# Performance work log

Hardware: AMD Instinct MI355X
Metric: run time of the kernel (lower is better)

## Reference

```python
"""Hybrid bidirectional encoder layer (parallel gated branches + product-key expert retrieval).

Inputs:
  x_prompt (BATCH, SEQ, D_MODEL), x_sample (DEC_BATCH, DEC_SEQ, D_MODEL), plus per-layer weights
  with a leading DEPTH axis (shared by both request groups).
Outputs:
  (y_prompt (BATCH, SEQ, D_MODEL), y_sample (DEC_BATCH, DEC_SEQ, D_MODEL)).

Per layer:
  h = RMSNorm(x); one combined projection h @ w_in -> [q | k | v | glu_a | glu_b | gates]
  branch A: Conformer conv module (GLU -> centred depthwise conv(31) -> LayerNorm -> swish -> pointwise to D_MODEL)
  branch B: dilated sliding-window attention, 3 head groups with (window, dilation) = (128,1),(512,4),(2048,16),
            partial rotary on the first quarter of each head dim; groups combined per head slot by softmax-denominator weights,
            then projected to D_MODEL
  merged = sigmoid(gate_B) * attn + sigmoid(gate_A) * conv; x = x + merged @ w_out
  x = x + PEER(RMSNorm(x))
Final RMSNorm.
"""
import jax, jax.numpy as jnp
from jax import lax
import numpy as np

D_MODEL = 1024
BATCH = 8
SEQ = 8192
DEPTH = 1
DEC_BATCH = 16
DEC_SEQ = 4096

HEAD_DIM = 64
N_GROUPS = 3
HEADS_PER_GROUP = 4
ATTN_WIDTH = N_GROUPS * HEADS_PER_GROUP * HEAD_DIM
ATTN_OUT_WIDTH = HEADS_PER_GROUP * HEAD_DIM
WINDOWS = (128, 512, 2048)
DILATIONS = (1, 4, 16)
ROT_DIM = HEAD_DIM // 4
ROPE_THETA = 500000.0
Q_BLOCK = 128
NEG_INF = -1e30
CONV_WIDTH = 512
CONV_KERNEL = 31
N_BRANCHES = 2
IN_COLS = 3 * ATTN_WIDTH + 2 * CONV_WIDTH + N_BRANCHES * D_MODEL
PEER_HEADS = 8
N_SUBKEYS = 128
N_EXPERTS = N_SUBKEYS * N_SUBKEYS
PEER_KEY_DIM = 256
PEER_TOPK = 16
TOKEN_BLOCK = 128
EPS = 1e-6


def rms_norm(x, g):
    xf = x.astype(jnp.float32)
    y = xf * lax.rsqrt(jnp.mean(xf * xf, axis=-1, keepdims=True) + EPS)
    return (y * g.astype(jnp.float32)).astype(x.dtype)


def partial_rotary(x, pos):
    half = ROT_DIM // 2
    inv = ROPE_THETA ** (-jnp.arange(half, dtype=jnp.float32) * 2.0 / ROT_DIM)
    ang = pos.astype(jnp.float32)[:, None] * inv[None, :]
    cos = jnp.cos(ang)[None, :, None, None, :]
    sin = jnp.sin(ang)[None, :, None, None, :]
    xf = x.astype(jnp.float32)
    x1 = xf[..., :half]
    x2 = xf[..., half:ROT_DIM]
    out = jnp.concatenate([x1 * cos - x2 * sin, x1 * sin + x2 * cos, xf[..., ROT_DIM:]], axis=-1)
    return out.astype(x.dtype)


def dilation_offsets():
    return np.stack([d * np.arange(-(w // (2 * d)), w // (2 * d) + 1)
                     for w, d in zip(WINDOWS, DILATIONS)]).astype(np.int32)


def dilated_attention(q, k, v):
    B, S = q.shape[0], q.shape[1]
    offs = jnp.asarray(dilation_offsets())
    scale = HEAD_DIM ** -0.5
    gather = jax.vmap(lambda t, ix: jnp.take(t, ix, axis=1), in_axes=(2, 0), out_axes=2)

    def block(i):
        start = i * Q_BLOCK
        pos = start + jnp.arange(Q_BLOCK, dtype=jnp.int32)
        idx = pos[None, :, None] + offs[:, None, :]
        valid = (idx >= 0) & (idx < S)
        idxc = jnp.clip(idx, 0, S - 1)
        qb = lax.dynamic_slice_in_dim(q, start, Q_BLOCK, axis=1)
        kb = gather(k, idxc)
        vb = gather(v, idxc)
        s = jnp.einsum('bqghd,bqgjhd->bqghj', qb, kb).astype(jnp.float32) * scale
        mask = jnp.transpose(valid, (1, 0, 2))[None, :, :, None, :]
        s = jnp.where(mask, s, NEG_INF)
        m = jnp.max(s, axis=-1, keepdims=True)
        p = jnp.exp(s - m)
        den = jnp.sum(p, axis=-1)
        o = jnp.einsum('bqghj,bqgjhd->bqghd', p.astype(vb.dtype), vb).astype(jnp.float32) / den[..., None]
        lse = m[..., 0] + jnp.log(den)
        w = jax.nn.softmax(lse, axis=2)
        out = jnp.sum(w[..., None] * o, axis=2)
        return out.astype(q.dtype)

    out = lax.map(block, jnp.arange(S // Q_BLOCK))
    return jnp.transpose(out, (1, 0, 2, 3, 4)).reshape(B, S, ATTN_OUT_WIDTH)


def conv_module(a, b, dw_w, dw_b, ln_g, ln_b, pw_w, pw_b):
    u = a * jax.nn.sigmoid(b)
    u = lax.conv_general_dilated(
        u, dw_w[:, None, :].astype(u.dtype), window_strides=(1,),
        padding=[(CONV_KERNEL // 2, CONV_KERNEL // 2)],
        dimension_numbers=('NWC', 'WIO', 'NWC'),
        feature_group_count=CONV_WIDTH) + dw_b
    uf = u.astype(jnp.float32)
    mu = jnp.mean(uf, axis=-1, keepdims=True)
    var = jnp.mean(jnp.square(uf - mu), axis=-1, keepdims=True)
    un = ((uf - mu) * lax.rsqrt(var + EPS) * ln_g.astype(jnp.float32) + ln_b.astype(jnp.float32)).astype(u.dtype)
    return jax.nn.silu(un) @ pw_w + pw_b


def peer(x, wq, keys, u, v):
    shape = x.shape
    t = x.reshape(-1, D_MODEL)
    n_blocks = t.shape[0] // TOKEN_BLOCK

    def block(xb):
        q = (xb @ wq).reshape(TOKEN_BLOCK, PEER_HEADS, 2, PEER_KEY_DIM // 2)
        s = jnp.einsum('thcd,hckd->thck', q, keys).astype(jnp.float32)
        s_top, i_top = lax.top_k(s, PEER_TOPK)
        cand = (s_top[:, :, 0, :, None] + s_top[:, :, 1, None, :]).reshape(TOKEN_BLOCK, PEER_HEADS, PEER_TOPK * PEER_TOPK)
        cand_id = (i_top[:, :, 0, :, None] * N_SUBKEYS + i_top[:, :, 1, None, :]).reshape(TOKEN_BLOCK, PEER_HEADS, PEER_TOPK * PEER_TOPK)
        best, sel = lax.top_k(cand, PEER_TOPK)
        ids = jnp.take_along_axis(cand_id, sel, axis=-1)
        g = jax.nn.softmax(best, axis=-1)
        u_sel = u[ids]
        v_sel = v[ids]
        act = jax.nn.gelu(jnp.einsum('td,thkd->thk', xb, u_sel).astype(jnp.float32), approximate=False)
        return jnp.einsum('thk,thkd->td', (g * act).astype(xb.dtype), v_sel)

    out = lax.map(block, t.reshape(n_blocks, TOKEN_BLOCK, D_MODEL))
    return out.reshape(shape)


def encoder_layer(x, norm1_g, w_in, b_gate, w_attn_up, conv_dw_w, conv_dw_b, conv_ln_g, conv_ln_b,
                  conv_pw_w, conv_pw_b, w_out, norm2_g, peer_wq, peer_keys, peer_u, peer_v):
    B, S, _ = x.shape
    h = rms_norm(x, norm1_g)
    proj = h @ w_in
    cuts = np.cumsum([ATTN_WIDTH, ATTN_WIDTH, ATTN_WIDTH, CONV_WIDTH, CONV_WIDTH]).tolist()
    q, k, vv, glu_a, glu_b, gates = jnp.split(proj, cuts, axis=-1)
    hs = (B, S, N_GROUPS, HEADS_PER_GROUP, HEAD_DIM)
    pos = jnp.arange(S, dtype=jnp.int32)
    q = partial_rotary(q.reshape(hs), pos)
    k = partial_rotary(k.reshape(hs), pos)
    attn = dilated_attention(q, k, vv.reshape(hs)) @ w_attn_up
    conv = conv_module(glu_a, glu_b, conv_dw_w, conv_dw_b, conv_ln_g, conv_ln_b, conv_pw_w, conv_pw_b)
    g = jax.nn.sigmoid((gates + b_gate).astype(jnp.float32)).astype(x.dtype).reshape(B, S, N_BRANCHES, D_MODEL)
    mixed = g[:, :, 0, :] * attn + g[:, :, 1, :] * conv
    x = x + mixed @ w_out
    x = x + peer(rms_norm(x, norm2_g), peer_wq, peer_keys, peer_u, peer_v)
    return x


def setup_inputs(seed: int = 0) -> dict:
    key = jax.random.key(seed)
    ks = jax.random.split(key, 20)
    f32 = jnp.float32
    nrm = lambda k, shape, s: jax.random.normal(k, shape, f32) * s
    L = DEPTH
    return {
        "x_prompt": nrm(ks[0], (BATCH, SEQ, D_MODEL), 1.0),
        "x_sample": nrm(ks[1], (DEC_BATCH, DEC_SEQ, D_MODEL), 1.0),
        "norm1_g": 1.0 + nrm(ks[2], (L, D_MODEL), 0.02),
        "w_in": nrm(ks[3], (L, D_MODEL, IN_COLS), D_MODEL ** -0.5),
        "b_gate": nrm(ks[4], (L, N_BRANCHES * D_MODEL), 0.02),
        "w_attn_up": nrm(ks[5], (L, ATTN_OUT_WIDTH, D_MODEL), ATTN_OUT_WIDTH ** -0.5),
        "conv_dw_w": nrm(ks[6], (L, CONV_KERNEL, CONV_WIDTH), CONV_KERNEL ** -0.5),
        "conv_dw_b": nrm(ks[7], (L, CONV_WIDTH), 0.02),
        "conv_ln_g": 1.0 + nrm(ks[8], (L, CONV_WIDTH), 0.02),
        "conv_ln_b": nrm(ks[9], (L, CONV_WIDTH), 0.02),
        "conv_pw_w": nrm(ks[10], (L, CONV_WIDTH, D_MODEL), CONV_WIDTH ** -0.5),
        "conv_pw_b": nrm(ks[11], (L, D_MODEL), 0.02),
        "w_out": nrm(ks[12], (L, D_MODEL, D_MODEL), D_MODEL ** -0.5),
        "norm2_g": 1.0 + nrm(ks[13], (L, D_MODEL), 0.02),
        "peer_wq": nrm(ks[14], (L, D_MODEL, PEER_HEADS * PEER_KEY_DIM), D_MODEL ** -0.5),
        "peer_keys": nrm(ks[15], (L, PEER_HEADS, 2, N_SUBKEYS, PEER_KEY_DIM // 2), (PEER_KEY_DIM // 2) ** -0.5),
        "peer_u": nrm(ks[16], (L, N_EXPERTS, D_MODEL), D_MODEL ** -0.5),
        "peer_v": nrm(ks[17], (L, N_EXPERTS, D_MODEL), (PEER_HEADS * PEER_TOPK) ** -0.5),
        "final_g": 1.0 + nrm(ks[18], (D_MODEL,), 0.02),
    }


def reference(x_prompt, x_sample, norm1_g, w_in, b_gate, w_attn_up, conv_dw_w, conv_dw_b, conv_ln_g,
              conv_ln_b, conv_pw_w, conv_pw_b, w_out, norm2_g, peer_wq, peer_keys, peer_u, peer_v, final_g):
    hp = x_prompt
    hsmp = x_sample
    for l in range(DEPTH):
        args = (norm1_g[l], w_in[l], b_gate[l], w_attn_up[l], conv_dw_w[l], conv_dw_b[l], conv_ln_g[l],
                conv_ln_b[l], conv_pw_w[l], conv_pw_b[l], w_out[l], norm2_g[l], peer_wq[l], peer_keys[l],
                peer_u[l], peer_v[l])
        hp = encoder_layer(hp, *args)
        hsmp = encoder_layer(hsmp, *args)
    y_prompt = rms_norm(hp, final_g)
    y_sample = rms_norm(hsmp, final_g)
    return (y_prompt, y_sample)
```

## Files before the change

kernel.hip:

```cpp
#include <hip/hip_runtime.h>
#include <hip/hip_cooperative_groups.h>
#include <cstdio>
#include <cmath>
#include <cstring>
namespace cg = cooperative_groups;

#define DI __device__ __forceinline__
typedef unsigned short bf16_t;
typedef short bf16x8 __attribute__((ext_vector_type(8)));
typedef short s16x4 __attribute__((ext_vector_type(4)));
typedef float f32x16 __attribute__((ext_vector_type(16)));
typedef __bf16 bf16v2 __attribute__((ext_vector_type(2)));
typedef float f32v2 __attribute__((ext_vector_type(2)));
typedef unsigned u32x4 __attribute__((ext_vector_type(4)));
typedef unsigned u32x2 __attribute__((ext_vector_type(2)));
#define SB_() __builtin_amdgcn_sched_barrier(0)
#define MFMA(a, b, c) __builtin_amdgcn_mfma_f32_32x32x16_bf16((a), (b), (c), 0, 0, 0)

constexpr int T_TOK = 131072;
constexpr int DM = 1024;
constexpr int NPANEL = T_TOK / 128;
constexpr int IN_COLS = 5376;
constexpr int N_EXP = 16384;

constexpr size_t OFF_WIN = 0;
constexpr size_t OFF_WUP = OFF_WIN + (size_t)5376 * 1024 * 2;
constexpr size_t OFF_PW = OFF_WUP + (size_t)1024 * 256 * 2;
constexpr size_t OFF_WOUT = OFF_PW + (size_t)1024 * 512 * 2;
constexpr size_t OFF_WQ = OFF_WOUT + (size_t)1024 * 1024 * 2;
constexpr size_t OFF_KEYS = OFF_WQ + (size_t)2048 * 1024 * 2;
constexpr size_t OFF_UB = OFF_KEYS + (size_t)16 * 128 * 128 * 2;
constexpr size_t OFF_VB = OFF_UB + (size_t)N_EXP * 1024 * 2;
constexpr size_t OFF_ROT = OFF_VB + (size_t)N_EXP * 1024 * 2;
constexpr size_t OFF_H = OFF_ROT + (size_t)8192 * 16 * 4;
constexpr size_t OFF_V = OFF_H + (size_t)T_TOK * 1024 * 2;
constexpr size_t OFF_CA = OFF_V + (size_t)T_TOK * 1024 * 2;
constexpr size_t OFF_AOP = OFF_CA + (size_t)T_TOK * 512 * 2;
constexpr size_t OFF_LSE = OFF_AOP + (size_t)T_TOK * 768 * 2;
constexpr size_t OFF_QP = OFF_LSE + (size_t)T_TOK * 12 * 4;
constexpr size_t OFF_CB = OFF_QP + (size_t)512 * 65536;
constexpr size_t WS_NEED = OFF_CB + (size_t)T_TOK * 128 * 4;
constexpr size_t OOFF_Q = 0;
constexpr size_t OOFF_K = (size_t)T_TOK * 768 * 2;
constexpr size_t OOFF_U = (size_t)T_TOK * 768 * 4;

#ifndef PSTEPS
#define PSTEPS 31
#endif
constexpr int SMEM_BYTES = 128 * 132 * 4 + 8192;
constexpr int LDT = 72;
constexpr int LDC = 132;

struct Params {
  const float *x_prompt, *x_sample, *norm1_g, *w_in, *b_gate, *w_attn_up, *conv_dw_w, *conv_dw_b, *conv_ln_g,
      *conv_ln_b, *conv_pw_w, *conv_pw_b, *w_out, *norm2_g, *peer_wq, *peer_keys, *peer_u, *peer_v, *final_g;
  float* out;
  char* ws;
  float if0, if1, if2, if3, if4, if5, if6, if7;
  int phase_lo, phase_hi;
};

DI unsigned pack_bf16(float a, float b) {
  f32v2 v = {a, b};
  return __builtin_bit_cast(unsigned, __builtin_convertvector(v, bf16v2));
}
DI float bf_lo(unsigned u) { return __uint_as_float(u << 16); }
DI float bf_hi(unsigned u) { return __uint_as_float(u & 0xffff0000u); }
DI int crow(int i, int h) { return (i & 3) + 8 * (i >> 2) + 4 * h; }
DI float sigmoidf_(float x) { return 1.0f / (1.0f + __expf(-x)); }
DI const float* xrow_ptr(const Params& p, int t) {
  return t < 65536 ? p.x_prompt + (size_t)t * DM : p.x_sample + (size_t)(t - 65536) * DM;
}
DI float wave_sum(float v) {
#pragma unroll
  for (int o = 32; o >= 1; o >>= 1) v += __shfl_xor(v, o);
  return v;
}
DI unsigned ord_key(float s) {
  unsigned u = __float_as_uint(s);
  return (u & 0x80000000u) ? ~u : (u | 0x80000000u);
}
DI float ord_dec(unsigned k) {
  unsigned b = (k & 0x80000000u) ? (k & 0x7fffffffu) : ~k;
  return __uint_as_float(b);
}
DI int win_colmap(int np) {
  if (np < 2304 || np >= 3328) return np;
  int t = (np - 2304) >> 7, r = (np - 2304) & 127;
  return r < 64 ? 2304 + 64 * t + r : 2816 + 64 * t + (r - 64);
}

DI void gemm_ldg(const bf16_t* ga, const bf16_t* gb, int lda, int ldb, int koff, u32x4 (&ra)[4], u32x4 (&rb)[4]) {
#pragma unroll
  for (int i = 0; i < 4; ++i) {
    ra[i] = *(const u32x4*)(ga + (size_t)(32 * i) * lda + koff);
    rb[i] = *(const u32x4*)(gb + (size_t)(32 * i) * ldb + koff);
  }
}
DI void gemm_sts(bf16_t* dA, bf16_t* dB, int r0, int c0, const u32x4 (&ra)[4], const u32x4 (&rb)[4]) {
#pragma unroll
  for (int i = 0; i < 4; ++i) {
    *(u32x4*)(dA + (r0 + 32 * i) * LDT + c0 * 8) = ra[i];
    *(u32x4*)(dB + (r0 + 32 * i) * LDT + c0 * 8) = rb[i];
  }
}
DI void gemm_mma(const bf16_t* a_, const bf16_t* b_, f32x16 (&acc)[2][2]) {
#pragma unroll
  for (int kk = 0; kk < 4; ++kk) {
    bf16x8 a0 = *(const bf16x8*)(a_ + kk * 16);
    bf16x8 a1 = *(const bf16x8*)(a_ + 32 * LDT + kk * 16);
    bf16x8 b0 = *(const bf16x8*)(b_ + kk * 16);
    bf16x8 b1 = *(const bf16x8*)(b_ + 32 * LDT + kk * 16);
    acc[0][0] = MFMA(a0, b0, acc[0][0]);
    acc[0][1] = MFMA(a0, b1, acc[0][1]);
    acc[1][0] = MFMA(a1, b0, acc[1][0]);
    acc[1][1] = MFMA(a1, b1, acc[1][1]);
  }
}
DI void gemm_tile(const bf16_t* __restrict__ A, int lda, const bf16_t* __restrict__ B, int ldb, int K,
                  f32x16 (&acc)[2][2], char* smem) {
  const int tid = threadIdx.x, lane = tid & 63, w = tid >> 6, wm = w >> 1, wn = w & 1;
  bf16_t* sA = (bf16_t*)smem;
  bf16_t* sB = sA + 2 * 128 * LDT;
  const int r0 = tid >> 3, c0 = tid & 7;
  const bf16_t* ga = A + (size_t)r0 * lda + c0 * 8;
  const bf16_t* gb = B + (size_t)r0 * ldb + c0 * 8;
  const int aoff = (wm * 64 + (lane & 31)) * LDT + (lane >> 5) * 8;
  const int boff = (wn * 64 + (lane & 31)) * LDT + (lane >> 5) * 8;
  u32x4 ra0[4], rb0[4], ra1[4], rb1[4];
  gemm_ldg(ga, gb, lda, ldb, 0, ra0, rb0);
  gemm_ldg(ga, gb, lda, ldb, 64, ra1, rb1);
  __syncthreads();
  gemm_sts(sA, sB, r0, c0, ra0, rb0);
  __syncthreads();
  const int nk = K >> 6;
#pragma unroll 1
  for (int kt = 0; kt < nk; kt += 2) {
    if (kt + 2 < nk) gemm_ldg(ga, gb, lda, ldb, (kt + 2) * 64, ra0, rb0);
    gemm_mma(sA + aoff, sB + boff, acc);
    gemm_sts(sA + 128 * LDT, sB + 128 * LDT, r0, c0, ra1, rb1);
    __syncthreads();
    if (kt + 3 < nk) gemm_ldg(ga, gb, lda, ldb, (kt + 3) * 64, ra1, rb1);
    gemm_mma(sA + 128 * LDT + aoff, sB + 128 * LDT + boff, acc);
    if (kt + 2 < nk) gemm_sts(sA, sB, r0, c0, ra0, rb0);
    __syncthreads();
  }
}
DI void gemm_tile_s(const bf16_t* __restrict__ A, int lda, const bf16_t* __restrict__ B, int ldb, int K,
                    f32x16 (&acc)[2][2], char* smem) {
  const int tid = threadIdx.x, lane = tid & 63, w = tid >> 6, wm = w >> 1, wn = w & 1;
  bf16_t* sA = (bf16_t*)smem;
  bf16_t* sB = sA + 2 * 128 * LDT;
  const int r0 = tid >> 3, c0 = tid & 7;
  const bf16_t* ga = A + (size_t)r0 * lda + c0 * 8;
  const bf16_t* gb = B + (size_t)r0 * ldb + c0 * 8;
  const int aoff = (wm * 64 + (lane & 31)) * LDT + (lane >> 5) * 8;
  const int boff = (wn * 64 + (lane & 31)) * LDT + (lane >> 5) * 8;
  u32x4 ra[4], rb[4];
  gemm_ldg(ga, gb, lda, ldb, 0, ra, rb);
  __syncthreads();
  gemm_sts(sA, sB, r0, c0, ra, rb);
  __syncthreads();
  const int nk = K >> 6;
#pragma unroll 1
  for (int kt = 0; kt < nk; ++kt) {
    const int cur = kt & 1;
    if (kt + 1 < nk) gemm_ldg(ga, gb, lda, ldb, (kt + 1) * 64, ra, rb);
    gemm_mma(sA + cur * 128 * LDT + aoff, sB + cur * 128 * LDT + boff, acc);
    if (kt + 1 < nk) gemm_sts(sA + (cur ^ 1) * 128 * LDT, sB + (cur ^ 1) * 128 * LDT, r0, c0, ra, rb);
    __syncthreads();
  }
}
DI void zero_acc(f32x16 (&acc)[2][2]) {
#pragma unroll
  for (int a = 0; a < 2; ++a)
#pragma unroll
    for (int b = 0; b < 2; ++b)
#pragma unroll
      for (int i = 0; i < 16; ++i) acc[a][b][i] = 0.f;
}
DI void acc_to_lds(const f32x16 (&acc)[2][2], float* sC) {
  const int tid = threadIdx.x, lane = tid & 63, w = tid >> 6, wm = w >> 1, wn = w & 1, h = lane >> 5;
#pragma unroll
  for (int mi = 0; mi < 2; ++mi)
#pragma unroll
    for (int ni = 0; ni < 2; ++ni)
#pragma unroll
      for (int i = 0; i < 16; ++i)
        sC[(wm * 64 + mi * 32 + crow(i, h)) * LDC + wn * 64 + ni * 32 + (lane & 31)] = acc[mi][ni][i];
  __syncthreads();
}
DI void ld8(const float* s, float (&v)[8]) {
  float4 a = *(const float4*)s, b = *(const float4*)(s + 4);
  v[0] = a.x; v[1] = a.y; v[2] = a.z; v[3] = a.w; v[4] = b.x; v[5] = b.y; v[6] = b.z; v[7] = b.w;
}
DI u32x4 pack8(const float (&v)[8]) {
  u32x4 o;
  o.x = pack_bf16(v[0], v[1]); o.y = pack_bf16(v[2], v[3]); o.z = pack_bf16(v[4], v[5]); o.w = pack_bf16(v[6], v[7]);
  return o;
}

DI void transpose_tile(const float* __restrict__ src, int N, bf16_t* __restrict__ dst, int K, int k0, int n0,
                       bool is_win, float* sT) {
  const int tid = threadIdx.x;
  __syncthreads();
#pragma unroll 4
  for (int i = 0; i < 16; ++i) {
    int k = i * 4 + (tid >> 6), nn = tid & 63;
    int np = n0 + nn;
    int col = is_win ? win_colmap(np) : np;
    sT[k * 65 + nn] = src[(size_t)(k0 + k) * N + col];
  }
  __syncthreads();
#pragma unroll 4
  for (int i = 0; i < 16; ++i) {
    int nn = i * 4 + (tid >> 6), k = tid & 63;
    float v = sT[k * 65 + nn];
    dst[(size_t)(n0 + nn) * K + k0 + k] = (bf16_t)(pack_bf16(v, 0.f) & 0xffff);
  }
}
DI void convert_flat(const float* __restrict__ src, bf16_t* __restrict__ dst, size_t n4) {
  for (size_t i = (size_t)blockIdx.x * 256 + threadIdx.x; i < n4; i += (size_t)gridDim.x * 256) {
    float4 v = ((const float4*)src)[i];
    u32x2 o; o.x = pack_bf16(v.x, v.y); o.y = pack_bf16(v.z, v.w);
    ((u32x2*)dst)[i] = o;
  }
}
constexpr float U_SCALE = 64.0f, V_SCALE = 32.0f;
DI unsigned pk4_fp8(float a, float b, float c, float d) {
  int r = 0;
  r = __builtin_amdgcn_cvt_pk_fp8_f32(a, b, r, false);
  r = __builtin_amdgcn_cvt_pk_fp8_f32(c, d, r, true);
  return (unsigned)r;
}
DI void convert_fp8(const float* __restrict__ src, u32x4* __restrict__ dst, size_t n16, float sc) {
  for (size_t i = (size_t)blockIdx.x * 256 + threadIdx.x; i < n16; i += (size_t)gridDim.x * 256) {
    const float4* s4 = (const float4*)src + i * 4;
    float4 a = s4[0], b = s4[1], c = s4[2], d = s4[3];
    u32x4 o;
    o.x = pk4_fp8(a.x * sc, a.y * sc, a.z * sc, a.w * sc);
    o.y = pk4_fp8(b.x * sc, b.y * sc, b.z * sc, b.w * sc);
    o.z = pk4_fp8(c.x * sc, c.y * sc, c.z * sc, c.w * sc);
    o.w = pk4_fp8(d.x * sc, d.y * sc, d.z * sc, d.w * sc);
    dst[i] = o;
  }
}
DI void phase_prep(const Params& p, char* smem) {
  const int tid = threadIdx.x;
  float* sT = (float*)smem;
  for (int tile = blockIdx.x; tile < 2304; tile += gridDim.x) {
    int tl = tile;
    if (tl < 1344) { transpose_tile(p.w_in, IN_COLS, (bf16_t*)(p.ws + OFF_WIN), 1024, (tl / 84) * 64, (tl % 84) * 64, true, sT); continue; }
    tl -= 1344;
    if (tl < 512) { transpose_tile(p.peer_wq, 2048, (bf16_t*)(p.ws + OFF_WQ), 1024, (tl / 32) * 64, (tl % 32) * 64, false, sT); continue; }
    tl -= 512;
    if (tl < 256) { transpose_tile(p.w_out, 1024, (bf16_t*)(p.ws + OFF_WOUT), 1024, (tl / 16) * 64, (tl % 16) * 64, false, sT); continue; }
    tl -= 256;
    if (tl < 128) { transpose_tile(p.conv_pw_w, 1024, (bf16_t*)(p.ws + OFF_PW), 512, (tl / 16) * 64, (tl % 16) * 64, false, sT); continue; }
    tl -= 128;
    transpose_tile(p.w_attn_up, 1024, (bf16_t*)(p.ws + OFF_WUP), 256, (tl / 16) * 64, (tl % 16) * 64, false, sT);
  }
  convert_flat(p.peer_keys, (bf16_t*)(p.ws + OFF_KEYS), (size_t)16 * 128 * 128 / 4);
  convert_fp8(p.peer_u, (u32x4*)(p.ws + OFF_UB), (size_t)N_EXP * 1024 / 16, U_SCALE);
  convert_fp8(p.peer_v, (u32x4*)(p.ws + OFF_VB), (size_t)N_EXP * 1024 / 16, V_SCALE);
  float* rot = (float*)(p.ws + OFF_ROT);
  for (int i = blockIdx.x * 256 + tid; i < 8192 * 8; i += gridDim.x * 256) {
    int pos = i >> 3, j = i & 7;
    float fr = j == 0 ? p.if0 : j == 1 ? p.if1 : j == 2 ? p.if2 : j == 3 ? p.if3 : j == 4 ? p.if4 : j == 5 ? p.if5 : j == 6 ? p.if6 : p.if7;
    float ang = (float)pos * fr;
    double a = (double)ang;
    double kq = rint(a * 0.15915494309189535);
    float r = (float)(a - kq * 6.283185307179586);
    rot[pos * 16 + j] = cosf(r);
    rot[pos * 16 + 8 + j] = sinf(r);
  }
  bf16_t* H = (bf16_t*)(p.ws + OFF_H);
  const int lane = tid & 63;
  for (int t = blockIdx.x * 4 + (tid >> 6); t < T_TOK; t += gridDim.x * 4) {
    const float* xr = xrow_ptr(p, t);
    float4 v[4];
    float ss = 0.f;
#pragma unroll
    for (int i = 0; i < 4; ++i) {
      v[i] = *(const float4*)(xr + i * 256 + lane * 4);
      ss += v[i].x * v[i].x + v[i].y * v[i].y + v[i].z * v[i].z + v[i].w * v[i].w;
    }
    ss = wave_sum(ss);
    float rstd = rsqrtf(ss * (1.0f / 1024.0f) + 1e-6f);
#pragma unroll
    for (int i = 0; i < 4; ++i) {
      float4 g = *(const float4*)(p.norm1_g + i * 256 + lane * 4);
      u32x2 o;
      o.x = pack_bf16(v[i].x * rstd * g.x, v[i].y * rstd * g.y);
      o.y = pack_bf16(v[i].z * rstd * g.z, v[i].w * rstd * g.w);
      *(u32x2*)(H + (size_t)t * 1024 + i * 256 + lane * 4) = o;
    }
  }
}

DI void phase_inproj(const Params& p, char* smem) {
  const int tid = threadIdx.x;
  const bf16_t* H = (const bf16_t*)(p.ws + OFF_H);
  const bf16_t* Win = (const bf16_t*)(p.ws + OFF_WIN);
  const float* rot = (const float*)(p.ws + OFF_ROT);
  bf16_t* Q = (bf16_t*)((char*)p.out + OOFF_Q);
  bf16_t* Kb = (bf16_t*)((char*)p.out + OOFF_K);
  bf16_t* U = (bf16_t*)((char*)p.out + OOFF_U);
  bf16_t* V = (bf16_t*)(p.ws + OFF_V);
  float* sC = (float*)smem;
  const int xcd = blockIdx.x & 7, slot = blockIdx.x >> 3, nslots = gridDim.x >> 3;
  for (int g = slot; g < 128 * 26; g += nslots) {
    const int pc = g / (8 * 26), rr_ = g - pc * 8 * 26;
    const int nt = rr_ >> 3, panel = xcd * 128 + pc * 8 + (rr_ & 7);
    const bf16_t* Ap = H + (size_t)panel * 128 * 1024;
    {
      f32x16 acc[2][2];
      zero_acc(acc);
      gemm_tile(Ap, 1024, Win + (size_t)nt * 128 * 1024, 1024, 1024, acc, smem);
      float* srot = (float*)(smem + 128 * LDC * 4);
      if (nt < 12) {
        const int t0p = panel * 128;
        const int pos0 = t0p < 65536 ? (t0p & 8191) : (t0p & 4095);
        const float4* rs4 = (const float4*)(rot + pos0 * 16) + tid * 2;
        float4 r0 = rs4[0], r1 = rs4[1];
        ((float4*)srot)[tid * 2] = r0; ((float4*)srot)[tid * 2 + 1] = r1;
      }
      acc_to_lds(acc, sC);
      const int c8 = tid & 15;
#pragma unroll 2
      for (int i = 0; i < 8; ++i) {
        const int row = i * 16 + (tid >> 4);
        const int t = panel * 128 + row;
        float v[8];
        ld8(sC + row * LDC + c8 * 8, v);
        if (nt < 12) {
          const int hc = c8 & 7;
          float pv[8];
#pragma unroll
          for (int j = 0; j < 8; ++j) pv[j] = __shfl_xor(v[j], 1);
          if (hc < 2) {
            const float* cs = srot + row * 16;
#pragma unroll
            for (int j = 0; j < 8; ++j) {
              float c = cs[j], s = cs[8 + j];
              v[j] = (hc == 0) ? (v[j] * c - pv[j] * s) : (pv[j] * s + v[j] * c);
            }
          }
          if (nt < 6) {
#pragma unroll
            for (int j = 0; j < 8; ++j) v[j] *= 0.125f;
            *(u32x4*)(Q + (size_t)t * 768 + nt * 128 + c8 * 8) = pack8(v);
          } else {
            *(u32x4*)(Kb + (size_t)t * 768 + (nt - 6) * 128 + c8 * 8) = pack8(v);
          }
        } else if (nt < 18) {
          *(u32x4*)(V + (size_t)t * 768 + (nt - 12) * 128 + c8 * 8) = pack8(v);
        } else {
          if (c8 < 8) {
            float b[8];
            ld8(sC + row * LDC + 64 + c8 * 8, b);
#pragma unroll
            for (int j = 0; j < 8; ++j) v[j] = v[j] * sigmoidf_(b[j]);
            *(u32x4*)(U + (size_t)t * 512 + (nt - 18) * 64 + c8 * 8) = pack8(v);
          }
        }
      }
    }
  }
}

DI void attn_item(const Params& p, int idx, char* smem) {
  const int tid = threadIdx.x, lane = tid & 63, w = tid >> 6, h = lane >> 5, l31 = lane & 31;
  const int tb = idx / 12, head = idx % 12, g = head >> 2;
  const int log2d = g * 2;
  const int t0 = tb * 128;
  const int S = t0 < 65536 ? 8192 : 4096;
  const int seq0 = t0 & ~(S - 1);
  const int li = (t0 - seq0) >> 7;
  const int r = li & ((1 << log2d) - 1), b = li >> log2d;
  const int Sc = S >> log2d;
  const bf16_t* Q = (const bf16_t*)((const char*)p.out + OOFF_Q);
  const bf16_t* Kb = (const bf16_t*)((const char*)p.out + OOFF_K);
  const bf16_t* V = (const bf16_t*)(p.ws + OFF_V);
  bf16_t* AOP = (bf16_t*)(p.ws + OFF_AOP);
  float* LSE = (float*)(p.ws + OFF_LSE);
  bf16_t* sK = (bf16_t*)smem;
  bf16_t* sV = sK + 256 * 72;
  unsigned* sV32 = (unsigned*)sV;
  const int kc0 = b * 128 - 64;
  __syncthreads();
#pragma unroll
  for (int i = 0; i < 8; ++i) {
    int chunk = tid + 256 * i;
    int key = chunk >> 3, c = chunk & 7;
    int kc = kc0 + key;
    u32x4 val = u32x4{0u, 0u, 0u, 0u};
    if (kc >= 0 && kc < Sc) val = *(const u32x4*)(Kb + (size_t)(seq0 + r + (kc << log2d)) * 768 + head * 64 + c * 8);
// ... 415 lines not shown
    for (int i = 0; i < 4; ++i) {
      float4 g = *(const float4*)(p.norm2_g + i * 256 + lane * 4);
      u32x2 o;
      o.x = pack_bf16(v[i].x * rstd * g.x, v[i].y * rstd * g.y);
      o.y = pack_bf16(v[i].z * rstd * g.z, v[i].w * rstd * g.w);
      *(u32x2*)(H + (size_t)t * 1024 + i * 256 + lane * 4) = o;
    }
  }
}

DI void phase_peerq(const Params& p, char* smem) {
  const int tid = threadIdx.x, lane = tid & 63, w = tid >> 6;
  PANEL_PTRS
  const int li16 = lane & 15, rg = lane >> 4, gbase = lane & 48;
  const unsigned pabp = slot_ab(li16 * 4) | (slot_ab(li16 * 4 + 1) << 8) | (slot_ab(li16 * 4 + 2) << 16) | (slot_ab(li16 * 4 + 3) << 24);
  const int xcd = blockIdx.x & 7, slot = blockIdx.x >> 3, nslots = gridDim.x >> 3;
  for (int g = slot; g < 128 * 8; g += nslots) {
    const int pc = g >> 6, rr_ = g & 63;
    const int hd = rr_ >> 3, panel = xcd * 128 + pc * 8 + (rr_ & 7);
    const int tbase = panel * 128;
    const bf16_t* Hp = H + (size_t)tbase * 1024;
#pragma unroll 1
    for (int c = 0; c < 2; ++c) {
      {
        f32x16 acc[2][2];
        zero_acc(acc);
        gemm_tile(Hp, 1024, Wq + (size_t)((hd * 2 + c) * 128) * 1024, 1024, 1024, acc, smem);
        acc_to_lds(acc, sC);
        store_tile_bf16(sC, QP, 128);
        __syncthreads();
      }
      {
        f32x16 acc[2][2];
        zero_acc(acc);
        gemm_tile_s(QP, 128, Keys + (size_t)(hd * 2 + c) * 128 * 128, 128, 128, acc, smem);
        acc_to_lds(acc, sC);
      }
#ifndef TOPK_REP
#define TOPK_REP 1
#endif
#pragma unroll 1
        for (int G_ = 0; G_ < 8 * TOPK_REP; ++G_) {
          const int row = w * 32 + (G_ & 7) * 4 + rg;
          unsigned k0mine = 0;
          if (c == 1) k0mine = topb[row * 16 + li16];
          unsigned v8[8];
          {
            float f[8];
            ld8(sC + row * LDC + li16 * 8, f);
#pragma unroll
            for (int q = 0; q < 8; ++q) v8[q] = (ord_key(f[q]) & ~127u) | (unsigned)(li16 * 8 + q);
          }
          const unsigned res = top16_from8(v8, li16);
          if (c == 0) {
            topb[row * 16 + li16] = res;
          } else {
            unsigned ck[4];
#pragma unroll
            for (int q = 0; q < 4; ++q) {
              const int a = (pabp >> (8 * q)) & 15, b = (pabp >> (8 * q + 4)) & 15;
              const unsigned ka = __shfl(k0mine, gbase | a), kb_ = __shfl(res, gbase | b);
              const float sum = ord_dec(ka & ~127u) + ord_dec(kb_ & ~127u);
              const int slot = li16 * 4 + q;
              ck[q] = slot < 50 ? ((ord_key(sum) & ~63u) | (unsigned)slot) : 0u;
            }
            const unsigned best = top16_from4(ck, li16);
            const int slot_b = (int)(best & 63u);
            const unsigned pk = __shfl(pabp, gbase | (slot_b >> 2));
            const unsigned ab = (pk >> (8 * (slot_b & 3))) & 255u;
            const unsigned i0 = __shfl(k0mine, gbase | (int)(ab & 15u)) & 127u;
            const unsigned i1 = __shfl(res, gbase | (int)(ab >> 4)) & 127u;
            const int id = (int)(i0 * 128u + i1);
            const float val = ord_dec(best & ~63u);
            const float top = __shfl(val, gbase);
            const float e = __expf(val - top);
            float es = e;
            es += __shfl_xor(es, 1); es += __shfl_xor(es, 2); es += __shfl_xor(es, 4); es += __shfl_xor(es, 8);
            char* rowp = (char*)(AOP + (size_t)(tbase + row) * 768);
            ((int*)(rowp + 512))[hd * 16 + li16] = id;
            ((float*)(rowp + 1024))[hd * 16 + li16] = e / es;
          }
        }
    }
  }
}

DI float gelu_exact(float x) { return 0.5f * x * (1.0f + erff(x * 0.70710678118654752f)); }
DI float dot2bf(unsigned a, unsigned b, float c) {
  return __builtin_amdgcn_fdot2_f32_bf16(__builtin_bit_cast(bf16v2, a), __builtin_bit_cast(bf16v2, b), c, false);
}
#define FMA2(a, b, c) __builtin_elementwise_fma((a), (b), (c))
#define CVT8(w, hi) __builtin_amdgcn_cvt_pk_f32_fp8((int)(w), (hi))
DI void peer_load_u(const unsigned char* UB, const int* idl, int ch, int sub, int li, u32x4 (&buf)[4][4]) {
#pragma unroll
  for (int g = 0; g < 4; ++g) {
    const int e = idl[(ch * 4 + g) * 4 + sub];
    const u32x4* urow = (const u32x4*)(UB + (size_t)e * 1024);
#pragma unroll
    for (int i = 0; i < 4; ++i) buf[g][i] = urow[i * 16 + li];
  }
}
DI void peer_comp_u(const u32x4 (&buf)[4][4], const f32v2 (&xf)[4][8], const float* gwl, float* cbuf, int ch, int sub, int li) {
  float mine = 0.f;
#pragma unroll
  for (int g = 0; g < 4; ++g) {
    f32v2 acc2 = {0.f, 0.f};
#pragma unroll
    for (int i = 0; i < 4; ++i) {
      acc2 = FMA2(CVT8(buf[g][i].x, false), xf[i][0], acc2);
      acc2 = FMA2(CVT8(buf[g][i].x, true), xf[i][1], acc2);
      acc2 = FMA2(CVT8(buf[g][i].y, false), xf[i][2], acc2);
      acc2 = FMA2(CVT8(buf[g][i].y, true), xf[i][3], acc2);
      acc2 = FMA2(CVT8(buf[g][i].z, false), xf[i][4], acc2);
      acc2 = FMA2(CVT8(buf[g][i].z, true), xf[i][5], acc2);
      acc2 = FMA2(CVT8(buf[g][i].w, false), xf[i][6], acc2);
      acc2 = FMA2(CVT8(buf[g][i].w, true), xf[i][7], acc2);
    }
    float acc = acc2.x + acc2.y;
    acc += __shfl_xor(acc, 1); acc += __shfl_xor(acc, 2); acc += __shfl_xor(acc, 4); acc += __shfl_xor(acc, 8);
    mine = (li == g) ? acc : mine;
  }
  if (li < 4) {
    const int j = (ch * 4 + li) * 4 + sub;
    cbuf[j] = gelu_exact(mine) * gwl[j] * (1.0f / V_SCALE);
  }
}
DI void peer_load_v(const unsigned char* VB, const int* idl, int ch, int lane, u32x4 (&buf)[16]) {
#pragma unroll
  for (int r = 0; r < 16; ++r) {
    const int e = idl[ch * 16 + r];
    buf[r] = ((const u32x4*)(VB + (size_t)e * 1024))[lane];
  }
}
DI void peer_comp_v(const u32x4 (&buf)[16], const float* cbuf, int ch, f32v2 (&o2)[8]) {
#pragma unroll
  for (int r = 0; r < 16; ++r) {
    const float c = cbuf[ch * 16 + r];
    const f32v2 c2 = {c, c};
    o2[0] = FMA2(c2, CVT8(buf[r].x, false), o2[0]);
    o2[1] = FMA2(c2, CVT8(buf[r].x, true), o2[1]);
    o2[2] = FMA2(c2, CVT8(buf[r].y, false), o2[2]);
    o2[3] = FMA2(c2, CVT8(buf[r].y, true), o2[3]);
    o2[4] = FMA2(c2, CVT8(buf[r].z, false), o2[4]);
    o2[5] = FMA2(c2, CVT8(buf[r].z, true), o2[5]);
    o2[6] = FMA2(c2, CVT8(buf[r].w, false), o2[6]);
    o2[7] = FMA2(c2, CVT8(buf[r].w, true), o2[7]);
  }
}
DI void wave_lds_sync() {
  __builtin_amdgcn_fence(__ATOMIC_RELEASE, "wavefront");
  __builtin_amdgcn_wave_barrier();
  __builtin_amdgcn_fence(__ATOMIC_ACQUIRE, "wavefront");
}
template <int MODE>
DI void phase_peer(const Params& p, char* smem, bool dummy) {
  const int tid = threadIdx.x, lane = tid & 63, w = tid >> 6, sub = lane >> 4, li = lane & 15;
  const bf16_t* XN = (const bf16_t*)(p.ws + OFF_H);
  const unsigned char* UB = (const unsigned char*)(p.ws + OFF_UB);
  const unsigned char* VB = (const unsigned char*)(p.ws + OFF_VB);
  const char* AOPc = p.ws + OFF_AOP;
  int* idl = (int*)smem + w * 384;
  float* gwl = (float*)(idl + 128);
  float* cbuf = (float*)(idl + 256);
  for (int t0 = blockIdx.x * 4 + w; t0 < T_TOK; t0 += gridDim.x * 4) {
    const int t = __builtin_amdgcn_readfirstlane(t0);
    const int* ids = (const int*)(AOPc + (size_t)t * 1536 + 512);
    const float* gw = (const float*)(AOPc + (size_t)t * 1536 + 1024);
    float* CBt = (float*)(p.ws + OFF_CB) + (size_t)t * 128;
    wave_lds_sync();
    {
      const int i0 = ids[lane], i1 = ids[64 + lane];
      idl[lane] = i0; idl[64 + lane] = i1;
      if (MODE != 2) { const float g0 = gw[lane], g1 = gw[64 + lane]; gwl[lane] = g0; gwl[64 + lane] = g1; }
      else { const float c0 = CBt[lane], c1 = CBt[64 + lane]; cbuf[lane] = c0; cbuf[64 + lane] = c1; }
    }
    if (MODE != 2) {
    f32v2 xf[4][8];
    {
      const u32x4* xrow = (const u32x4*)(XN + (size_t)t * 1024);
#pragma unroll
      for (int i = 0; i < 4; ++i) {
        u32x4 a = xrow[i * 32 + li * 2], b = xrow[i * 32 + li * 2 + 1];
        const float sc = 1.0f / U_SCALE;
        xf[i][0] = f32v2{bf_lo(a.x) * sc, bf_hi(a.x) * sc}; xf[i][1] = f32v2{bf_lo(a.y) * sc, bf_hi(a.y) * sc};
        xf[i][2] = f32v2{bf_lo(a.z) * sc, bf_hi(a.z) * sc}; xf[i][3] = f32v2{bf_lo(a.w) * sc, bf_hi(a.w) * sc};
        xf[i][4] = f32v2{bf_lo(b.x) * sc, bf_hi(b.x) * sc}; xf[i][5] = f32v2{bf_lo(b.y) * sc, bf_hi(b.y) * sc};
        xf[i][6] = f32v2{bf_lo(b.z) * sc, bf_hi(b.z) * sc}; xf[i][7] = f32v2{bf_lo(b.w) * sc, bf_hi(b.w) * sc};
      }
    }
    wave_lds_sync();
    {
      u32x4 bA[4][4], bB[4][4];
      peer_load_u(UB, idl, 0, sub, li, bA);
      SB_();
#pragma unroll 1
      for (int ch = 0; ch < 8; ch += 2) {
        peer_load_u(UB, idl, ch + 1, sub, li, bB);
        SB_();
        peer_comp_u(bA, xf, gwl, cbuf, ch, sub, li);
        SB_();
        if (ch + 2 < 8) peer_load_u(UB, idl, ch + 2, sub, li, bA);
        SB_();
        peer_comp_u(bB, xf, gwl, cbuf, ch + 1, sub, li);
        SB_();
      }
    }
    }
    wave_lds_sync();
    if (MODE == 1) { CBt[lane] = cbuf[lane]; CBt[64 + lane] = cbuf[64 + lane]; continue; }
    f32v2 o2[8];
#pragma unroll
    for (int i = 0; i < 8; ++i) o2[i] = f32v2{0.f, 0.f};
    {
      u32x4 vA[16], vB[16];
      peer_load_v(VB, idl, 0, lane, vA);
      SB_();
#pragma unroll 1
      for (int ch = 0; ch < 8; ch += 2) {
        peer_load_v(VB, idl, ch + 1, lane, vB);
        SB_();
        peer_comp_v(vA, cbuf, ch, o2);
        SB_();
        if (ch + 2 < 8) peer_load_v(VB, idl, ch + 2, lane, vA);
        SB_();
        peer_comp_v(vB, cbuf, ch + 1, o2);
        SB_();
      }
    }
    const float* xo = p.out + (size_t)t * 1024 + lane * 16;
    float* yo = (dummy ? (float*)(p.ws + OFF_V) + (size_t)(t & 65535) * 1024 : p.out + (size_t)t * 1024) + lane * 16;
    float o[16];
    float ss = 0.f;
#pragma unroll
    for (int q = 0; q < 4; ++q) {
      float4 a = *(const float4*)(xo + q * 4);
      o[q * 4 + 0] = o2[q * 2].x + a.x; o[q * 4 + 1] = o2[q * 2].y + a.y;
      o[q * 4 + 2] = o2[q * 2 + 1].x + a.z; o[q * 4 + 3] = o2[q * 2 + 1].y + a.w;
    }
#pragma unroll
    for (int i = 0; i < 16; ++i) ss += o[i] * o[i];
    ss = wave_sum(ss);
    const float rstd = rsqrtf(ss * (1.0f / 1024.0f) + 1e-6f);
#pragma unroll
    for (int q = 0; q < 4; ++q) {
      float4 g = *(const float4*)(p.final_g + lane * 16 + q * 4);
      *(float4*)(yo + q * 4) = make_float4(o[q * 4 + 0] * rstd * g.x, o[q * 4 + 1] * rstd * g.y, o[q * 4 + 2] * rstd * g.z, o[q * 4 + 3] * rstd * g.w);
    }
  }
}

__global__ void __launch_bounds__(256, 2) mega_kernel(Params p) {
  __shared__ __attribute__((aligned(16))) char smem[SMEM_BYTES];
  cg::grid_group grid = cg::this_grid();
#ifndef PHASE_MASK
#define PHASE_MASK 31
#endif
  const int lo = p.phase_lo, hi = p.phase_hi;
#ifndef PROBE_DUP
#define PROBE_DUP 0
#endif
  if (PROBE_DUP & 1) {
    phase_prep(p, smem); grid.sync();
    phase_inproj(p, smem); grid.sync();
    phase_mixers(p, smem); grid.sync();
  }
  if (PROBE_DUP & 4) { phase_prep(p, smem); grid.sync(); phase_inproj(p, smem); grid.sync(); }
  if (PROBE_DUP & 8) { phase_prep(p, smem); grid.sync(); }
  if (lo <= 0 && 0 < hi) { if (PHASE_MASK & 1) phase_prep(p, smem); if (1 < hi) grid.sync(); }
  if (lo <= 1 && 1 < hi) { if (PHASE_MASK & 2) phase_inproj(p, smem); if (2 < hi) grid.sync(); }
  if (lo <= 2 && 2 < hi) { if (PHASE_MASK & 4) phase_mixers(p, smem); if (3 < hi) grid.sync(); }
  if (lo <= 3 && 3 < hi) {
    if (PHASE_MASK & 8) {
      phase_combine(p); grid.sync();
      phase_mixed(p, smem); grid.sync();
      phase_x1(p, smem); grid.sync();
      phase_xn2(p); grid.sync();
      phase_peerq(p, smem);
    }
    if (4 < hi) grid.sync();
  }
  if (PROBE_DUP & 2) { phase_peer<0>(p, smem, true); grid.sync(); }
  if (lo <= 4 && 4 < hi) { if (PHASE_MASK & 16) { phase_peer<1>(p, smem, false); grid.sync(); phase_peer<2>(p, smem, false); } }
}

extern "C" void kernel_launch(void* const* d_in, const int* in_sizes, int n_in, void* d_out, int out_size,
                              void* d_ws, size_t ws_size, hipStream_t stream) {
  (void)in_sizes; (void)n_in; (void)out_size;
  if (ws_size < WS_NEED) {
    fprintf(stderr, "workspace too small: %zu < %zu\n", ws_size, (size_t)WS_NEED);
    return;
  }
  static int grid_blocks = 0;
  if (!grid_blocks) {
    int dev = 0, cus = 0, per_cu = 0;
    hipGetDevice(&dev);
    hipDeviceGetAttribute(&cus, hipDeviceAttributeMultiprocessorCount, dev);
    hipOccupancyMaxActiveBlocksPerMultiprocessor(&per_cu, mega_kernel, 256, 0);
    if (per_cu < 1) per_cu = 1;
    if (per_cu > 2) per_cu = 2;
    grid_blocks = cus * per_cu;
    if (grid_blocks > 512) grid_blocks = 512;
  }
  Params p;
  memset(&p, 0, sizeof(p));
  const float** pp = (const float**)&p;
  for (int i = 0; i < 19; ++i) pp[i] = (const float*)d_in[i];
  p.out = (float*)d_out;
  p.ws = (char*)d_ws;
  { float* f = &p.if0; for (int i = 0; i < 8; ++i) f[i] = (float)pow(500000.0, -(double)i * 2.0 / 16.0); }
  p.phase_lo = 0;
  p.phase_hi = 5;
  void* args[] = {&p};
  hipError_t e = hipLaunchCooperativeKernel((void*)mega_kernel, dim3(grid_blocks), dim3(256), args, 0, stream);
  if (e != hipSuccess) fprintf(stderr, "cooperative launch failed: %s (grid %d)\n", hipGetErrorString(e), grid_blocks);
}
```

Measured before the change: 9.625 ms.

## Split PEER expert tables into column quarters so gathers hit a smaller working set

Repacks the fp8 U and V expert tables into four 256-column slabs. The PEER U and V phases now loop over slabs: U accumulates partial dot products per slab in the CB buffer, and V accumulates partial outputs in place along with a per-token sum of squares. The aim is that each pass gathers from a 4 MB slab that can stay in cache, rather than from the full 16 MB table. In exchange, token metadata and outputs are re-read and re-written four times, and the final RMSNorm becomes a separate pass over the output.

```diff
diff --git a/kernel.hip b/kernel.hip
--- a/kernel.hip
+++ b/kernel.hip
@@ -39,7 +39,8 @@
 constexpr size_t OFF_LSE = OFF_AOP + (size_t)T_TOK * 768 * 2;
 constexpr size_t OFF_QP = OFF_LSE + (size_t)T_TOK * 12 * 4;
 constexpr size_t OFF_CB = OFF_QP + (size_t)512 * 65536;
-constexpr size_t WS_NEED = OFF_CB + (size_t)T_TOK * 128 * 4;
+constexpr size_t OFF_SS = OFF_CB + (size_t)T_TOK * 128 * 4;
+constexpr size_t WS_NEED = OFF_SS + (size_t)T_TOK * 4;
 constexpr size_t OOFF_Q = 0;
 constexpr size_t OOFF_K = (size_t)T_TOK * 768 * 2;
 constexpr size_t OOFF_U = (size_t)T_TOK * 768 * 4;
@@ -242,7 +243,8 @@
     o.y = pk4_fp8(b.x * sc, b.y * sc, b.z * sc, b.w * sc);
     o.z = pk4_fp8(c.x * sc, c.y * sc, c.z * sc, c.w * sc);
     o.w = pk4_fp8(d.x * sc, d.y * sc, d.z * sc, d.w * sc);
-    dst[i] = o;
+    const size_t e = i >> 6; const int c16 = (int)(i & 63);
+    dst[(size_t)(c16 >> 4) * (N_EXP * 16) + e * 16 + (c16 & 15)] = o;
   }
 }
 DI void phase_prep(const Params& p, char* smem) {
@@ -964,99 +966,152 @@
   __builtin_amdgcn_wave_barrier();
   __builtin_amdgcn_fence(__ATOMIC_ACQUIRE, "wavefront");
 }
-template <int MODE>
-DI void phase_peer(const Params& p, char* smem, bool dummy) {
+DI void phase_peer_u(const Params& p, char* smem) {
   const int tid = threadIdx.x, lane = tid & 63, w = tid >> 6, sub = lane >> 4, li = lane & 15;
   const bf16_t* XN = (const bf16_t*)(p.ws + OFF_H);
-  const unsigned char* UB = (const unsigned char*)(p.ws + OFF_UB);
-  const unsigned char* VB = (const unsigned char*)(p.ws + OFF_VB);
   const char* AOPc = p.ws + OFF_AOP;
   int* idl = (int*)smem + w * 384;
-  float* gwl = (float*)(idl + 128);
+#pragma unroll 1
+  for (int k = 0; k < 4; ++k) {
+    const unsigned char* UBk = (const unsigned char*)(p.ws + OFF_UB) + (size_t)k * (N_EXP * 256);
+#pragma unroll 1
+    for (int t0 = blockIdx.x * 4 + w; t0 < T_TOK; t0 += gridDim.x * 4) {
+      const int t = __builtin_amdgcn_readfirstlane(t0);
+      const int* ids = (const int*)(AOPc + (size_t)t * 1536 + 512);
+      const float* gw = (const float*)(AOPc + (size_t)t * 1536 + 1024);
+      float* CBt = (float*)(p.ws + OFF_CB) + (size_t)t * 128;
+      wave_lds_sync();
+      { const int i0 = ids[lane], i1 = ids[64 + lane]; idl[lane] = i0; idl[64 + lane] = i1; }
+      f32v2 xf[8];
+      {
+        const u32x4* xrow = (const u32x4*)(XN + (size_t)t * 1024 + k * 256 + li * 16);
+        u32x4 a = xrow[0], b = xrow[1];
+        const float sc = 1.0f / U_SCALE;
+        xf[0] = f32v2{bf_lo(a.x) * sc, bf_hi(a.x) * sc}; xf[1] = f32v2{bf_lo(a.y) * sc, bf_hi(a.y) * sc};
+        xf[2] = f32v2{bf_lo(a.z) * sc, bf_hi(a.z) * sc}; xf[3] = f32v2{bf_lo(a.w) * sc, bf_hi(a.w) * sc};
+        xf[4] = f32v2{bf_lo(b.x) * sc, bf_hi(b.x) * sc}; xf[5] = f32v2{bf_lo(b.y) * sc, bf_hi(b.y) * sc};
+        xf[6] = f32v2{bf_lo(b.z) * sc, bf_hi(b.z) * sc}; xf[7] = f32v2{bf_lo(b.w) * sc, bf_hi(b.w) * sc};
+      }
+      wave_lds_sync();
+      u32x4 bA[16], bB[16];
+#pragma unroll
+      for (int g = 0; g < 16; ++g) bA[g] = *(const u32x4*)(UBk + (size_t)idl[g * 4 + sub] * 256 + li * 16);
+#pragma unroll
+      for (int g = 0; g < 16; ++g) bB[g] = *(const u32x4*)(UBk + (size_t)idl[(16 + g) * 4 + sub] * 256 + li * 16);
+      const int j0 = li * 4 + sub, j1 = (16 + li) * 4 + sub;
+      float pr0 = 0.f, pr1 = 0.f, gg0 = 0.f, gg1 = 0.f;
+      if (k > 0) { pr0 = CBt[j0]; pr1 = CBt[j1]; }
+      if (k == 3) { gg0 = gw[j0]; gg1 = gw[j1]; }
+      SB_();
+      float mine0 = 0.f, mine1 = 0.f;
+#pragma unroll
+      for (int g = 0; g < 16; ++g) {
+        f32v2 acc2 = {0.f, 0.f};
+        acc2 = FMA2(CVT8(bA[g].x, false), xf[0], acc2); acc2 = FMA2(CVT8(bA[g].x, true), xf[1], acc2);
+        acc2 = FMA2(CVT8(bA[g].y, false), xf[2], acc2); acc2 = FMA2(CVT8(bA[g].y, true), xf[3], acc2);
+        acc2 = FMA2(CVT8(bA[g].z, false), xf[4], acc2); acc2 = FMA2(CVT8(bA[g].z, true), xf[5], acc2);
+        acc2 = FMA2(CVT8(bA[g].w, false), xf[6], acc2); acc2 = FMA2(CVT8(bA[g].w, true), xf[7], acc2);
+        float acc = acc2.x + acc2.y;
+        acc += __shfl_xor(acc, 1); acc += __shfl_xor(acc, 2); acc += __shfl_xor(acc, 4); acc += __shfl_xor(acc, 8);
+        mine0 = (li == g) ? acc : mine0;
+      }
+#pragma unroll
+      for (int g = 0; g < 16; ++g) {
+        f32v2 acc2 = {0.f, 0.f};
+        acc2 = FMA2(CVT8(bB[g].x, false), xf[0], acc2); acc2 = FMA2(CVT8(bB[g].x, true), xf[1], acc2);
+        acc2 = FMA2(CVT8(bB[g].y, false), xf[2], acc2); acc2 = FMA2(CVT8(bB[g].y, true), xf[3], acc2);
+        acc2 = FMA2(CVT8(bB[g].z, false), xf[4], acc2); acc2 = FMA2(CVT8(bB[g].z, true), xf[5], acc2);
+        acc2 = FMA2(CVT8(bB[g].w, false), xf[6], acc2); acc2 = FMA2(CVT8(bB[g].w, true), xf[7], acc2);
+        float acc = acc2.x + acc2.y;
+        acc += __shfl_xor(acc, 1); acc += __shfl_xor(acc, 2); acc += __shfl_xor(acc, 4); acc += __shfl_xor(acc, 8);
+        mine1 = (li == g) ? acc : mine1;
+      }
+      float c0 = pr0 + mine0, c1 = pr1 + mine1;
+      if (k == 3) { c0 = gelu_exact(c0) * gg0 * (1.0f / V_SCALE); c1 = gelu_exact(c1) * gg1 * (1.0f / V_SCALE); }
+      CBt[j0] = c0; CBt[j1] = c1;
+    }
+  }
+}
+
+DI void phase_peer_v(const Params& p, char* smem) {
+  const int tid = threadIdx.x, lane = tid & 63, w = tid >> 6, sub = lane >> 4, li = lane & 15;
+  const char* AOPc = p.ws + OFF_AOP;
+  int* idl = (int*)smem + w * 384;
   float* cbuf = (float*)(idl + 256);
+  float* SS = (float*)(p.ws + OFF_SS);
+#pragma unroll 1
+  for (int k = 0; k < 4; ++k) {
+    const unsigned char* VBk = (const unsigned char*)(p.ws + OFF_VB) + (size_t)k * (N_EXP * 256);
+#pragma unroll 1
+    for (int t0 = blockIdx.x * 4 + w; t0 < T_TOK; t0 += gridDim.x * 4) {
+      const int t = __builtin_amdgcn_readfirstlane(t0);
+      const int* ids = (const int*)(AOPc + (size_t)t * 1536 + 512);
+      const float* CBt = (const float*)(p.ws + OFF_CB) + (size_t)t * 128;
+      wave_lds_sync();
+      {
+        const int i0 = ids[lane], i1 = ids[64 + lane];
+        const float c0 = CBt[lane], c1 = CBt[64 + lane];
+        idl[lane] = i0; idl[64 + lane] = i1; cbuf[lane] = c0; cbuf[64 + lane] = c1;
+      }
+      float* zp = p.out + (size_t)t * 1024 + k * 256 + li * 16 + sub * 4;
+      const float4 x4 = *(const float4*)zp;
+      wave_lds_sync();
+      u32x4 bA[16], bB[16];
+#pragma unroll
+      for (int g = 0; g < 16; ++g) bA[g] = *(const u32x4*)(VBk + (size_t)idl[g * 4 + sub] * 256 + li * 16);
+#pragma unroll
+      for (int g = 0; g < 16; ++g) bB[g] = *(const u32x4*)(VBk + (size_t)idl[(16 + g) * 4 + sub] * 256 + li * 16);
+      SB_();
+      f32v2 o2[8];
+#pragma unroll
+      for (int i = 0; i < 8; ++i) o2[i] = f32v2{0.f, 0.f};
+#pragma unroll
+      for (int g = 0; g < 16; ++g) {
+        const float c = cbuf[g * 4 + sub];
+        const f32v2 c2 = {c, c};
+        o2[0] = FMA2(c2, CVT8(bA[g].x, false), o2[0]); o2[1] = FMA2(c2, CVT8(bA[g].x, true), o2[1]);
+        o2[2] = FMA2(c2, CVT8(bA[g].y, false), o2[2]); o2[3] = FMA2(c2, CVT8(bA[g].y, true), o2[3]);
+        o2[4] = FMA2(c2, CVT8(bA[g].z, false), o2[4]); o2[5] = FMA2(c2, CVT8(bA[g].z, true), o2[5]);
+        o2[6] = FMA2(c2, CVT8(bA[g].w, false), o2[6]); o2[7] = FMA2(c2, CVT8(bA[g].w, true), o2[7]);
+      }
+#pragma unroll
+      for (int g = 0; g < 16; ++g) {
+        const float c = cbuf[(16 + g) * 4 + sub];
+        const f32v2 c2 = {c, c};
+        o2[0] = FMA2(c2, CVT8(bB[g].x, false), o2[0]); o2[1] = FMA2(c2, CVT8(bB[g].x, true), o2[1]);
+        o2[2] = FMA2(c2, CVT8(bB[g].y, false), o2[2]); o2[3] = FMA2(c2, CVT8(bB[g].y, true), o2[3]);
+        o2[4] = FMA2(c2, CVT8(bB[g].z, false), o2[4]); o2[5] = FMA2(c2, CVT8(bB[g].z, true), o2[5]);
+        o2[6] = FMA2(c2, CVT8(bB[g].w, false), o2[6]); o2[7] = FMA2(c2, CVT8(bB[g].w, true), o2[7]);
+      }
+      float o[16];
+#pragma unroll
+      for (int i = 0; i < 8; ++i) {
+        float a = o2[i].x, b = o2[i].y;
+        a += __shfl_xor(a, 16); a += __shfl_xor(a, 32);
+        b += __shfl_xor(b, 16); b += __shfl_xor(b, 32);
+        o[2 * i] = a; o[2 * i + 1] = b;
+      }
+      float4 z;
+      z.x = x4.x + (sub == 0 ? o[0] : sub == 1 ? o[4] : sub == 2 ? o[8] : o[12]);
+      z.y = x4.y + (sub == 0 ? o[1] : sub == 1 ? o[5] : sub == 2 ? o[9] : o[13]);
+      z.z = x4.z + (sub == 0 ? o[2] : sub == 1 ? o[6] : sub == 2 ? o[10] : o[14]);
+      z.w = x4.w + (sub == 0 ? o[3] : sub == 1 ? o[7] : sub == 2 ? o[11] : o[15]);
+      *(float4*)zp = z;
+      float ss = wave_sum(z.x * z.x + z.y * z.y + z.z * z.z + z.w * z.w);
+      if (lane == 0) SS[t] = (k == 0 ? 0.f : SS[t]) + ss;
+    }
+  }
+  __syncthreads();
+#pragma unroll 1
   for (int t0 = blockIdx.x * 4 + w; t0 < T_TOK; t0 += gridDim.x * 4) {
     const int t = __builtin_amdgcn_readfirstlane(t0);
-    const int* ids = (const int*)(AOPc + (size_t)t * 1536 + 512);
-    const float* gw = (const float*)(AOPc + (size_t)t * 1536 + 1024);
-    float* CBt = (float*)(p.ws + OFF_CB) + (size_t)t * 128;
-    wave_lds_sync();
-    {
-      const int i0 = ids[lane], i1 = ids[64 + lane];
-      idl[lane] = i0; idl[64 + lane] = i1;
-      if (MODE != 2) { const float g0 = gw[lane], g1 = gw[64 + lane]; gwl[lane] = g0; gwl[64 + lane] = g1; }
-      else { const float c0 = CBt[lane], c1 = CBt[64 + lane]; cbuf[lane] = c0; cbuf[64 + lane] = c1; }
-    }
-    if (MODE != 2) {
-    f32v2 xf[4][8];
-    {
-      const u32x4* xrow = (const u32x4*)(XN + (size_t)t * 1024);
-#pragma unroll
-      for (int i = 0; i < 4; ++i) {
-        u32x4 a = xrow[i * 32 + li * 2], b = xrow[i * 32 + li * 2 + 1];
-        const float sc = 1.0f / U_SCALE;
-        xf[i][0] = f32v2{bf_lo(a.x) * sc, bf_hi(a.x) * sc}; xf[i][1] = f32v2{bf_lo(a.y) * sc, bf_hi(a.y) * sc};
-        xf[i][2] = f32v2{bf_lo(a.z) * sc, bf_hi(a.z) * sc}; xf[i][3] = f32v2{bf_lo(a.w) * sc, bf_hi(a.w) * sc};
-        xf[i][4] = f32v2{bf_lo(b.x) * sc, bf_hi(b.x) * sc}; xf[i][5] = f32v2{bf_lo(b.y) * sc, bf_hi(b.y) * sc};
-        xf[i][6] = f32v2{bf_lo(b.z) * sc, bf_hi(b.z) * sc}; xf[i][7] = f32v2{bf_lo(b.w) * sc, bf_hi(b.w) * sc};
-      }
-    }
-    wave_lds_sync();
-    {
-      u32x4 bA[4][4], bB[4][4];
-      peer_load_u(UB, idl, 0, sub, li, bA);
-      SB_();
-#pragma unroll 1
-      for (int ch = 0; ch < 8; ch += 2) {
-        peer_load_u(UB, idl, ch + 1, sub, li, bB);
-        SB_();
-        peer_comp_u(bA, xf, gwl, cbuf, ch, sub, li);
-        SB_();
-        if (ch + 2 < 8) peer_load_u(UB, idl, ch + 2, sub, li, bA);
-        SB_();
-        peer_comp_u(bB, xf, gwl, cbuf, ch + 1, sub, li);
-        SB_();
-      }
-    }
-    }
-    wave_lds_sync();
-    if (MODE == 1) { CBt[lane] = cbuf[lane]; CBt[64 + lane] = cbuf[64 + lane]; continue; }
-    f32v2 o2[8];
-#pragma unroll
-    for (int i = 0; i < 8; ++i) o2[i] = f32v2{0.f, 0.f};
-    {
-      u32x4 vA[16], vB[16];
-      peer_load_v(VB, idl, 0, lane, vA);
-      SB_();
-#pragma unroll 1
-      for (int ch = 0; ch < 8; ch += 2) {
-        peer_load_v(VB, idl, ch + 1, lane, vB);
-        SB_();
-        peer_comp_v(vA, cbuf, ch, o2);
-        SB_();
-        if (ch + 2 < 8) peer_load_v(VB, idl, ch + 2, lane, vA);
-        SB_();
-        peer_comp_v(vB, cbuf, ch + 1, o2);
-        SB_();
-      }
-    }
-    const float* xo = p.out + (size_t)t * 1024 + lane * 16;
-    float* yo = (dummy ? (float*)(p.ws + OFF_V) + (size_t)(t & 65535) * 1024 : p.out + (size_t)t * 1024) + lane * 16;
-    float o[16];
-    float ss = 0.f;
+    const float rstd = rsqrtf(SS[t] * (1.0f / 1024.0f) + 1e-6f);
+    float* zo = p.out + (size_t)t * 1024;
 #pragma unroll
     for (int q = 0; q < 4; ++q) {
-      float4 a = *(const float4*)(xo + q * 4);
-      o[q * 4 + 0] = o2[q * 2].x + a.x; o[q * 4 + 1] = o2[q * 2].y + a.y;
-      o[q * 4 + 2] = o2[q * 2 + 1].x + a.z; o[q * 4 + 3] = o2[q * 2 + 1].y + a.w;
-    }
-#pragma unroll
-    for (int i = 0; i < 16; ++i) ss += o[i] * o[i];
-    ss = wave_sum(ss);
-    const float rstd = rsqrtf(ss * (1.0f / 1024.0f) + 1e-6f);
-#pragma unroll
-    for (int q = 0; q < 4; ++q) {
-      float4 g = *(const float4*)(p.final_g + lane * 16 + q * 4);
-      *(float4*)(yo + q * 4) = make_float4(o[q * 4 + 0] * rstd * g.x, o[q * 4 + 1] * rstd * g.y, o[q * 4 + 2] * rstd * g.z, o[q * 4 + 3] * rstd * g.w);
+      float4 z = *(const float4*)(zo + q * 256 + lane * 4);
+      float4 g = *(const float4*)(p.final_g + q * 256 + lane * 4);
+      *(float4*)(zo + q * 256 + lane * 4) = make_float4(z.x * rstd * g.x, z.y * rstd * g.y, z.z * rstd * g.z, z.w * rstd * g.w);
     }
   }
 }
@@ -1091,8 +1146,7 @@
     }
     if (4 < hi) grid.sync();
   }
-  if (PROBE_DUP & 2) { phase_peer<0>(p, smem, true); grid.sync(); }
-  if (lo <= 4 && 4 < hi) { if (PHASE_MASK & 16) { phase_peer<1>(p, smem, false); grid.sync(); phase_peer<2>(p, smem, false); } }
+  if (lo <= 4 && 4 < hi) { if (PHASE_MASK & 16) { phase_peer_u(p, smem); grid.sync(); phase_peer_v(p, smem); } }
 }
 
 extern "C" void kernel_launch(void* const* d_in, const int* in_sizes, int n_in, void* d_out, int out_size,
```

After: 9.057 ms. 5.9% less time.
